# Kernel optimization log

Hardware: AMD Instinct MI355X
Metric: run time of the kernel (lower is better)

## Reference

```python
"""Two layers of a hybrid causal decoder trunk with parallel head groups (Hymba-style).

Each layer has three sandwich-normalised sub-layers (RMSNorm before and after, post-norm output added to the residual):
  1. token mixing: one combined input projection whose columns are split into three head groups
     A = RWKV-7 time mixing (6 heads x 64), B = forgetting attention / FoX (6 heads x 64),
     C = stick-breaking attention (4 heads x 64); group outputs are concatenated (width 1024) and
     passed through one output projection.
  2. cross-attention (4 heads) into 256 fixed memory tokens.
  3. dense SwiGLU FFN (hidden 2816).
No positional encoding: position enters only through the RWKV recurrence, FoX forget gates and stick-breaking.
RWKV-7 value residual: layer 0's RWKV value vectors are shared into later layers.

Inputs: x (BATCH, SEQ, D_MODEL) float32, mem (BATCH, 256, D_MODEL) float32, per-layer weights stacked on a leading DEPTH axis.
Output: (BATCH, SEQ, D_MODEL).
"""
import jax, jax.numpy as jnp
from jax import lax

D_MODEL = 1024
BATCH = 16
SEQ = 2048
DEPTH = 2

HEAD_DIM = 64
A_HEADS = 6
B_HEADS = 6
C_HEADS = 4
A_WIDTH = A_HEADS * HEAD_DIM
B_WIDTH = B_HEADS * HEAD_DIM
C_WIDTH = C_HEADS * HEAD_DIM
MIX_WIDTH = A_WIDTH + B_WIDTH + C_WIDTH
DECAY_LORA = 64
AAA_LORA = 64
GATE_LORA = 128
VRES_LORA = 32
A_COLS = 3 * A_WIDTH + DECAY_LORA + AAA_LORA + GATE_LORA
B_COLS = 3 * B_WIDTH + B_HEADS
C_COLS = 3 * C_WIDTH
IN_COLS = A_COLS + B_COLS + C_COLS
A_SPLITS = (A_WIDTH, 2 * A_WIDTH, 3 * A_WIDTH, 3 * A_WIDTH + DECAY_LORA, 3 * A_WIDTH + DECAY_LORA + AAA_LORA)
B_SPLITS = (B_WIDTH, 2 * B_WIDTH, 3 * B_WIDTH)
C_SPLITS = (C_WIDTH, 2 * C_WIDTH)
MEM_LEN = 256
MEM_HEADS = 4
MEM_HEAD_DIM = D_MODEL // MEM_HEADS
D_FF = -(-(8 * D_MODEL) // (3 * 256)) * 256
Q_BLOCK = 128
RMS_EPS = 1e-6
GN_EPS = 64e-5
ATTN_SCALE = HEAD_DIM ** -0.5
MEM_SCALE = MEM_HEAD_DIM ** -0.5


def _rmsnorm(x, g):
    xf = x.astype(jnp.float32)
    y = xf * lax.rsqrt(jnp.mean(xf * xf, axis=-1, keepdims=True) + RMS_EPS)
    return (y * g.astype(jnp.float32)).astype(x.dtype)


def _split_heads(z, n_heads):
    b, t, _ = z.shape
    return z.reshape(b, t, n_heads, -1).transpose(0, 2, 1, 3)


def _merge_heads(z):
    b, h, t, d = z.shape
    return z.transpose(0, 2, 1, 3).reshape(b, t, h * d)


def _query_blocks(z):
    b, h, t = z.shape[:3]
    z = z.reshape((b, h, t // Q_BLOCK, Q_BLOCK) + z.shape[3:])
    return jnp.moveaxis(z, 2, 0)


def _unblock(o):
    nb, b, h, q, d = o.shape
    return jnp.moveaxis(o, 0, 2).reshape(b, h, nb * q, d)


def _rwkv7_scan(r, w, k, v, a, b):
    """Generalised delta rule S_t = S_{t-1}(diag(w_t) + a_t b_t^T) + v_t k_t^T, y_t = S_t r_t.
    All inputs (B,T,H,N); S is (B,H,N_value,N_key)."""
    bsz, t, h, n = r.shape
    seq_first = lambda u: jnp.moveaxis(u.astype(jnp.float32), 1, 0)

    def step(S, inp):
        r_t, w_t, k_t, v_t, a_t, b_t = inp
        Sa = jnp.einsum('bhij,bhj->bhi', S, a_t)
        S = S * w_t[:, :, None, :] + Sa[..., None] * b_t[:, :, None, :] + v_t[..., None] * k_t[:, :, None, :]
        return S, jnp.einsum('bhij,bhj->bhi', S, r_t)

    S0 = jnp.zeros((bsz, h, n, n), jnp.float32)
    _, y = lax.scan(step, S0, (seq_first(r), seq_first(w), seq_first(k), seq_first(v), seq_first(a), seq_first(b)))
    return jnp.moveaxis(y, 0, 1)


def _rwkv7_mixer(z, mu, w0, w_up, a0, a_up, g_up, k_k, k_a, r_k, gn_g, gn_b, v_first, vres):
    z_prev = jnp.pad(z[:, :-1], ((0, 0), (1, 0), (0, 0)))
    z = z + (z_prev - z) * mu
    r, k, v, wd, ad, gd = jnp.split(z, A_SPLITS, axis=-1)
    w_log = -jax.nn.softplus(-(w0 + jnp.tanh(wd) @ w_up)) - 0.5
    decay = jnp.exp(-jnp.exp(w_log.astype(jnp.float32)))
    a = jax.nn.sigmoid(a0 + ad @ a_up)
    g = jax.nn.sigmoid(gd) @ g_up
    if vres is None:
        v_first = v
    else:
        v_bias, v_down, v_up = vres
        v = v + (v_first - v) * jax.nn.sigmoid(v_bias + (v @ v_down) @ v_up)
    bsz, t, _ = z.shape
    hs = lambda u: u.reshape(bsz, t, A_HEADS, HEAD_DIM)
    kk = hs(k * k_k).astype(jnp.float32)
    kk = kk * lax.rsqrt(jnp.maximum(jnp.sum(kk * kk, axis=-1, keepdims=True), 1e-24))
    k = k * (1.0 + (a - 1.0) * k_a)
    r4, k4, v4, a4 = hs(r), hs(k), hs(v), hs(a)
    y = _rwkv7_scan(r4, hs(decay), k4, v4, -kk, kk * a4.astype(jnp.float32))
    mean = jnp.mean(y, axis=-1, keepdims=True)
    var = jnp.mean(jnp.square(y - mean), axis=-1, keepdims=True)
    y = ((y - mean) * lax.rsqrt(var + GN_EPS)).reshape(bsz, t, A_WIDTH) * gn_g + gn_b
    bonus = (jnp.sum(r4 * k4 * r_k, axis=-1, keepdims=True) * v4).reshape(bsz, t, A_WIDTH)
    return (y.astype(z.dtype) + bonus) * g, v_first


def _fox_mixer(z, f_bias):
    q, k, v, fl = jnp.split(z, B_SPLITS, axis=-1)
    logf = jax.nn.log_sigmoid((fl + f_bias).astype(jnp.float32))
    c = jnp.cumsum(logf, axis=1).transpose(0, 2, 1)
    q, k, v = (_split_heads(u, B_HEADS) for u in (q, k, v))
    t = q.shape[2]
    k_pos = jnp.arange(t)

    def block(args):
        q_blk, c_blk, blk = args
        s = jnp.einsum('bhqd,bhkd->bhqk', q_blk, k).astype(jnp.float32) * ATTN_SCALE
        s = s + c_blk[..., None] - c[:, :, None, :]
        q_pos = blk * Q_BLOCK + jnp.arange(Q_BLOCK)
        s = jnp.where(k_pos[None, :] <= q_pos[:, None], s, -jnp.inf)
        p = jax.nn.softmax(s, axis=-1)
        return jnp.einsum('bhqk,bhkd->bhqd', p.astype(v.dtype), v)

    o = lax.map(block, (_query_blocks(q), _query_blocks(c), jnp.arange(t // Q_BLOCK)))
    return _merge_heads(_unblock(o))


def _stick_breaking_mixer(z):
    q, k, v = jnp.split(z, C_SPLITS, axis=-1)
    q, k, v = (_split_heads(u, C_HEADS) for u in (q, k, v))
    t = q.shape[2]
    k_pos = jnp.arange(t)

    def block(args):
        q_blk, blk = args
        logits = jnp.einsum('bhqd,bhkd->bhqk', q_blk, k).astype(jnp.float32) * ATTN_SCALE
        q_pos = blk * Q_BLOCK + jnp.arange(Q_BLOCK)
        mask = k_pos[None, :] < q_pos[:, None]
        log_rest = jnp.where(mask, jax.nn.log_sigmoid(-logits), 0.0)
        later = lax.cumsum(log_rest, axis=3, reverse=True) - log_rest
        att = jnp.where(mask, jnp.exp(jax.nn.log_sigmoid(logits) + later), 0.0)
        return jnp.einsum('bhqk,bhkd->bhqd', att.astype(v.dtype), v)

    o = lax.map(block, (_query_blocks(q), jnp.arange(t // Q_BLOCK)))
    return _merge_heads(_unblock(o))


def _memory_attention(h, mem_n, wq, wkv, wo):
    q = _split_heads(h @ wq, MEM_HEADS)
    mk, mv = jnp.split(mem_n @ wkv, 2, axis=-1)
    mk, mv = _split_heads(mk, MEM_HEADS), _split_heads(mv, MEM_HEADS)
    s = jnp.einsum('bhqd,bhkd->bhqk', q, mk).astype(jnp.float32) * MEM_SCALE
    p = jax.nn.softmax(s, axis=-1)
    o = jnp.einsum('bhqk,bhkd->bhqd', p.astype(mv.dtype), mv)
    return _merge_heads(o) @ wo


def setup_inputs(seed: int = 0) -> dict:
    key = jax.random.key(seed)
    keys = iter(jax.random.split(key, 48))
    nrm = lambda shape, scale: jax.random.normal(next(keys), shape, jnp.float32) * scale
    uni = lambda shape, lo, hi: jax.random.uniform(next(keys), shape, jnp.float32, lo, hi)
    gain = lambda shape: 1.0 + nrm(shape, 0.02)
    L, D = DEPTH, D_MODEL
    return {
        "x": nrm((BATCH, SEQ, D), 1.0),
        "mem": nrm((BATCH, MEM_LEN, D), 1.0),
        "norm_mix_pre": gain((L, D)),
        "norm_mix_post": gain((L, D)),
        "w_in": nrm((L, D, IN_COLS), D ** -0.5),
        "shift_mu": uni((L, A_COLS), 0.0, 1.0),
        "rwkv_w0": uni((L, A_WIDTH), -6.5, -1.0),
        "rwkv_w_up": nrm((L, DECAY_LORA, A_WIDTH), 0.1 * DECAY_LORA ** -0.5),
        "rwkv_a0": nrm((L, A_WIDTH), 0.1),
        "rwkv_a_up": nrm((L, AAA_LORA, A_WIDTH), 0.5 * AAA_LORA ** -0.5),
        "rwkv_g_up": nrm((L, GATE_LORA, A_WIDTH), GATE_LORA ** -0.5),
        "rwkv_k_k": 0.85 + nrm((L, A_WIDTH), 0.02),
        "rwkv_k_a": gain((L, A_WIDTH)),
        "rwkv_r_k": -0.04 + nrm((L, A_HEADS, HEAD_DIM), 0.02),
        "rwkv_gn_g": gain((L, A_WIDTH)),
        "rwkv_gn_b": nrm((L, A_WIDTH), 0.02),
        "vres_bias": 1.0 + nrm((L - 1, A_WIDTH), 0.1),
        "vres_down": nrm((L - 1, A_WIDTH, VRES_LORA), A_WIDTH ** -0.5),
        "vres_up": nrm((L - 1, VRES_LORA, A_WIDTH), 0.5 * VRES_LORA ** -0.5),
        "fox_f_bias": uni((L, B_HEADS), 1.0, 4.0),
        "w_out": nrm((L, MIX_WIDTH, D), MIX_WIDTH ** -0.5),
        "norm_mem_pre": gain((L, D)),
        "norm_mem_post": gain((L, D)),
        "norm_mem_kv": gain((L, D)),
        "mem_wq": nrm((L, D, D), D ** -0.5),
        "mem_wkv": nrm((L, D, 2 * D), D ** -0.5),
        "mem_wo": nrm((L, D, D), D ** -0.5),
        "norm_ffn_pre": gain((L, D)),
        "norm_ffn_post": gain((L, D)),
        "ffn_w_gu": nrm((L, D, 2 * D_FF), D ** -0.5),
        "ffn_w_down": nrm((L, D_FF, D), D_FF ** -0.5),
    }


def reference(x, mem, norm_mix_pre, norm_mix_post, w_in, shift_mu, rwkv_w0, rwkv_w_up, rwkv_a0, rwkv_a_up,
              rwkv_g_up, rwkv_k_k, rwkv_k_a, rwkv_r_k, rwkv_gn_g, rwkv_gn_b, vres_bias, vres_down, vres_up,
              fox_f_bias, w_out, norm_mem_pre, norm_mem_post, norm_mem_kv, mem_wq, mem_wkv, mem_wo,
              norm_ffn_pre, norm_ffn_post, ffn_w_gu, ffn_w_down):
    v_first = None
    for l in range(DEPTH):
        h = _rmsnorm(x, norm_mix_pre[l])
        z_a, z_b, z_c = jnp.split(h @ w_in[l], (A_COLS, A_COLS + B_COLS), axis=-1)
        vres = None if l == 0 else (vres_bias[l - 1], vres_down[l - 1], vres_up[l - 1])
        y_a, v_first = _rwkv7_mixer(z_a, shift_mu[l], rwkv_w0[l], rwkv_w_up[l], rwkv_a0[l], rwkv_a_up[l],
                                    rwkv_g_up[l], rwkv_k_k[l], rwkv_k_a[l], rwkv_r_k[l], rwkv_gn_g[l],
                                    rwkv_gn_b[l], v_first, vres)
        y_b = _fox_mixer(z_b, fox_f_bias[l])
        y_c = _stick_breaking_mixer(z_c)
        mixed = jnp.concatenate([y_a, y_b, y_c], axis=-1) @ w_out[l]
        x = x + _rmsnorm(mixed, norm_mix_post[l])
        h = _rmsnorm(x, norm_mem_pre[l])
        mem_n = _rmsnorm(mem, norm_mem_kv[l])
        x = x + _rmsnorm(_memory_attention(h, mem_n, mem_wq[l], mem_wkv[l], mem_wo[l]), norm_mem_post[l])
        h = _rmsnorm(x, norm_ffn_pre[l])
        gate, up = jnp.split(h @ ffn_w_gu[l], 2, axis=-1)
        x = x + _rmsnorm((jax.nn.silu(gate) * up) @ ffn_w_down[l], norm_ffn_post[l])
    return x
```

## Files before the change

kernel.hip:

```cpp
#include <hip/hip_runtime.h>
#include <hip/hip_cooperative_groups.h>
#include <cstdio>
#include <cstdint>
namespace cg = cooperative_groups;
__device__ __forceinline__ int fresh_tid() { int t = threadIdx.x; asm volatile("" : "+v"(t)); return t; }
__device__ __forceinline__ int fresh_s(int v) { asm volatile("" : "+s"(v)); return v; }
namespace pg8 {
#define PG8_LAS __attribute__((address_space(3)))
typedef unsigned short bf16_t;
typedef short bf16x8 __attribute__((ext_vector_type(8)));
typedef float f32x4 __attribute__((ext_vector_type(4)));
typedef unsigned u32x4 __attribute__((ext_vector_type(4)));
constexpr int BM = 256, BK = 64, HALF = 128, HTB = HALF * BK * 2  , STAGE_BYTES = 8 * HTB, NXCD = 8, WGM = 8;

__host__ __device__ __forceinline__ int lds_byte(int r, int c) { const int st = (r >> 4) * 2 + (c >> 5), rr = r & 15, cc = c & 31, ob = rr * 64 + cc * 2; return st * 1024 + (ob ^ (((ob >> 9) & 1) << 5)); }
__host__ __device__ __forceinline__ void stage_rc(int b, int& R, int& C) { const int st = b / 1024, sb = b % 1024, swz = sb ^ (((sb >> 9) & 1) << 5); R = (st >> 1) * 16 + swz / 64; C = (st & 1) * 32 + (swz % 64) / 2; }
__host__ __device__ __forceinline__ int perm32(int rho) { const int n = rho >> 4, i = rho & 15; return 8 * (i >> 2) + 4 * n + (i & 3); }

struct Unit { int pm, pn; };
struct Gemm { const bf16_t* A; const bf16_t* Bt; int M, N, K; int lda; int s1, d1, s2, d2; };

struct StaticOrder {
    int nM, nN, nwg, G, c;
    __host__ __device__ void init(int M, int N, int G_, int c_) { nM = M / BM; nN = N / BM; nwg = nM * nN; G = G_; c = c_; }
// ... 354 lines not shown
            float s[8];
            { const float c0 = lo16(zc[k].x), c1 = hi16(zc[k].x), c2 = lo16(zc[k].y), c3 = hi16(zc[k].y), c4 = lo16(zc[k].z), c5 = hi16(zc[k].z), c6 = lo16(zc[k].w), c7 = hi16(zc[k].w);
              s[0] = c0 + (lo16(zp[k].x) - c0) * m0.x; s[1] = c1 + (hi16(zp[k].x) - c1) * m0.y; s[2] = c2 + (lo16(zp[k].y) - c2) * m0.z; s[3] = c3 + (hi16(zp[k].y) - c3) * m0.w;
              s[4] = c4 + (lo16(zp[k].z) - c4) * m1.x; s[5] = c5 + (hi16(zp[k].z) - c5) * m1.y; s[6] = c6 + (lo16(zp[k].w) - c6) * m1.z; s[7] = c7 + (hi16(zp[k].w) - c7) * m1.w; }
            bf16_t* dst;
            if (ch < 48) { dst = (l == 0) ? vfirst + (size_t)tok * 384 + 8 * ch : lin + (size_t)tok * Kl + 256 + 8 * ch; }
            else { const int c2 = 8 * (ch - 48); dst = lin + (size_t)tok * Kl + c2;
                if (c2 < 64) {
#pragma unroll
                    for (int e = 0; e < 8; ++e) s[e] = 1.0f - 2.0f * __builtin_amdgcn_rcpf(__expf(2.0f * s[e]) + 1.0f);
                } else if (c2 >= 128) {
#pragma unroll
                    for (int e = 0; e < 8; ++e) s[e] = sigmoidf_(s[e]);
                } }
            u32x4 o; o.x = pk2(s[0], s[1]); o.y = pk2(s[2], s[3]); o.z = pk2(s[4], s[5]); o.w = pk2(s[6], s[7]);
            if (okv[k]) *(u32x4*)dst = o;
        }
    }
    {
        float* ktmax = (float*)(p.ws + 512 * 1024);
        for (int item = gw; item < 96 * 32; item += ngw) { const int bh = item >> 5, tile = item & 31, b = bh / 6, h = bh % 6;
            const bf16_t* kp = z + ((size_t)b * T + tile * 64 + lane) * ZP + 1792 + h * 64; float ss = 0.f;
#pragma unroll
            for (int c8 = 0; c8 < 8; ++c8) { const u32x4 w = *(const u32x4*)(kp + 8 * c8); const float a0 = lo16(w.x), a1 = hi16(w.x), a2 = lo16(w.y), a3 = hi16(w.y), a4 = lo16(w.z), a5 = hi16(w.z), a6 = lo16(w.w), a7 = hi16(w.w);
                ss += (a0 * a0 + a1 * a1) + (a2 * a2 + a3 * a3) + (a4 * a4 + a5 * a5) + (a6 * a6 + a7 * a7); }
#pragma unroll
            for (int o = 1; o < 64; o <<= 1) ss = fmaxf(ss, __shfl_xor(ss, o));
            if (lane == 0) ktmax[item] = sqrtf(ss); }
    }
    if (gw < 96) {
        const int b = gw / 6, h = gw % 6; const float* fl = (const float*)(p.ws + WS_FL); float* cb = (float*)(p.ws + WS_CBUF) + (size_t)gw * T;
        const float fb = p.in[19][l * 6 + h]; float carry = 0.f;
        for (int i0 = 0; i0 < 32; i0 += 8) {
            float fv[8];
#pragma unroll
            for (int i = 0; i < 8; ++i) fv[i] = fl[(size_t)(b * T + 64 * (i0 + i) + lane) * 8 + h];
#pragma unroll
            for (int i = 0; i < 8; ++i) {
                float v = logsigmoidf_(fv[i] + fb);
#pragma unroll
                for (int o = 1; o < 64; o <<= 1) { const float u = __shfl_up(v, o); if (lane >= o) v += u; }
                v += carry; cb[64 * (i0 + i) + lane] = v * LOG2E; carry = __shfl(v, 63);
            }
        }
    }
}

typedef float f32x2 __attribute__((ext_vector_type(2)));
__device__ __forceinline__ void rwkv_prep2(const Params& p, int l, int gw, int ngw, int lane) {
    const bf16_t* z = (const bf16_t*)(p.ws + WS_R1); bf16_t* lo = (bf16_t*)(p.ws + WS_R2); const bf16_t* vfirst = (const bf16_t*)(p.ws + WS_VFIRST);
    bf16_t* rk = (bf16_t*)p.out; bf16_t* vfin = (bf16_t*)(p.ws + WS_VFIN); float* gend = (float*)(p.ws + WS_GEND); float* scal = (float*)(p.ws + WS_SCAL);
    const int Nl = l ? 1536 : 1280;
    for (int item = gw; item < NB * 256 * 6; item += ngw) {
        const int h = item % 6, bw = item / 6, b = bw >> 8, win = bw & 255; const int hj = h * 64 + lane;
        const float mu_r = p.in[5][l * A_COLS + hj], mu_k = p.in[5][l * A_COLS + 384 + hj], mu_v = p.in[5][l * A_COLS + 768 + hj];
        const float w0 = p.in[6][l * 384 + hj], a0 = p.in[8][l * 384 + hj], k_k = p.in[11][l * 384 + hj], k_a = p.in[12][l * 384 + hj], r_k = p.in[13][l * 384 + hj];
        const float vbias = l ? p.in[16][hj] : 0.f;
        const size_t tok0 = (size_t)b * T + 8 * win;
        float pr = 0.f, pk = 0.f, pv = 0.f;
        if (win > 0) { const bf16_t* zq = z + (tok0 - 1) * ZP; pr = bf2f(zq[hj]); pk = bf2f(zq[384 + hj]); pv = bf2f(zq[768 + hj]); }
        float zr[8], zk[8], zv[8], wl[8], al[8], vl[8], vf[8];
#pragma unroll
        for (int i = 0; i < 8; ++i) { const size_t tok = tok0 + i; const bf16_t* zp_ = z + tok * ZP; const bf16_t* lor = lo + tok * Nl;
            zr[i] = bf2f(zp_[hj]); zk[i] = bf2f(zp_[384 + hj]); zv[i] = bf2f(zp_[768 + hj]); wl[i] = bf2f(lor[hj]); al[i] = bf2f(lor[384 + hj]);
            vl[i] = 0.f; vf[i] = 0.f; if (l) { vl[i] = bf2f(lor[1152 + hj]); vf[i] = bf2f(vfirst[tok * 384 + hj]); } }
        float G = 1.0f;
#pragma unroll
        for (int i = 0; i < 8; ++i) { const size_t tok = tok0 + i;
            const float r = zr[i] + (pr - zr[i]) * mu_r, k = zk[i] + (pk - zk[i]) * mu_k; float v = zv[i] + (pv - zv[i]) * mu_v;
            pr = zr[i]; pk = zk[i]; pv = zv[i];
            if (l) v = v + (vf[i] - v) * sigmoidf_(vbias + vl[i]);
            const float xw = w0 + wl[i];
            const float wlog = -(fmaxf(-xw, 0.f) + __logf(1.0f + __expf(-fabsf(xw)))) - 0.5f;
            const float dec = __expf(-__expf(wlog));
            const float a = sigmoidf_(a0 + al[i]);
            float kk = k * k_k; const float n2 = wave_sum(kk * kk); kk *= rsqrtf(fmaxf(n2, 1e-24f));
            const float k2 = k * (1.0f + (a - 1.0f) * k_a);
            const float bvv = kk * a;
            const float br = wave_sum(bvv * r), kr = wave_sum(k2 * r), bon = wave_sum(r * k2 * r_k);
            const float Gp = G; G = Gp * dec; const float iG = __builtin_amdgcn_rcpf(G);
            lo[tok * Nl + hj] = (bf16_t)f2bf(-kk * Gp); lo[tok * Nl + 384 + hj] = (bf16_t)f2bf(bvv * iG);
            rk[tok * 768 + hj] = (bf16_t)f2bf(r * G); rk[tok * 768 + 384 + hj] = (bf16_t)f2bf(k2 * iG);
            vfin[tok * 384 + hj] = (bf16_t)f2bf(v);
            if (lane == 0) *(f32x4*)(scal + (tok * 6 + h) * 4) = (f32x4){br, kr, bon, 0.f};
        }
        gend[(tok0 >> 3) * 384 + hj] = G;
    }
}

#define DPP_ADD(x, ctrl) ((x) + __int_as_float(__builtin_amdgcn_update_dpp(0, __float_as_int(x), (ctrl), 0xF, 0xF, true)))
__device__ __forceinline__ float red8(float x) { x = DPP_ADD(x, 0xB1); x = DPP_ADD(x, 0x4E); x = DPP_ADD(x, 0x141); return x; }
__device__ __forceinline__ f32x2 fma2(f32x2 a, f32x2 b, f32x2 c) { return __builtin_elementwise_fma(a, b, c); }
#define SCAN_BAR() asm volatile("s_waitcnt vmcnt(0) lgkmcnt(0)\n\ts_barrier" ::: "memory")
#define SCAN_BAR_L() asm volatile("s_waitcnt lgkmcnt(0)\n\ts_barrier" ::: "memory")

__device__ __forceinline__ void scan_unit(const Params& p, int l, int bh, unsigned char* ldsb, int tid, int lane, int wave, bool store) {
    const int b = bh / 6, h = bh % 6;
    constexpr int BUFSZ = 6 * 2048 + 128 + 256;
    float* base = (float*)ldsb; float* Ybase = base + 2 * BUFSZ;
    if (wave < 4) {
        const int rp = tid >> 3, cgp = tid & 7;
        f32x2 Sa0 = {0.f, 0.f}, Sa1 = Sa0, Sa2 = Sa0, Sa3 = Sa0, Sb0 = Sa0, Sb1 = Sa0, Sb2 = Sa0, Sb3 = Sa0;
        SCAN_BAR();
        for (int c = 0; c < T / 32; ++c) {
            const float* buf = base + (c & 1) * BUFSZ; float* Y = Ybase + (c & 1) * 2048;
            const float* AT = buf; const float* RT = buf + 2048; const float* BH = buf + 4096; const float* KH = buf + 6144; const float* Vv = buf + 8192; const float* SC = buf + 12288; const float* GE = buf + 12416;
#define SCAN_LD(X, tt_) do { const int t_ = (tt_) < 32 ? (tt_) : 31; const int o_ = t_ * 64 + 8 * cgp; \
                X##a0 = *(const f32x4*)(AT + o_); X##a1 = *(const f32x4*)(AT + o_ + 4); X##q0 = *(const f32x4*)(RT + o_); X##q1 = *(const f32x4*)(RT + o_ + 4); \
                X##b0 = *(const f32x4*)(BH + o_); X##b1 = *(const f32x4*)(BH + o_ + 4); X##k0 = *(const f32x4*)(KH + o_); X##k1 = *(const f32x4*)(KH + o_ + 4); \
                X##va = Vv[t_ * 64 + rp]; X##vb = Vv[t_ * 64 + rp + 32]; X##br = SC[t_ * 4]; X##kr = SC[t_ * 4 + 1]; } while (0)
#define SCAN_STEP(X, tt_) do { \
                f32x2 t0 = Sa0 * X##a0.xy; t0 = fma2(Sa1, X##a0.zw, t0); t0 = fma2(Sa2, X##a1.xy, t0); t0 = fma2(Sa3, X##a1.zw, t0); \
                f32x2 t1 = Sb0 * X##a0.xy; t1 = fma2(Sb1, X##a0.zw, t1); t1 = fma2(Sb2, X##a1.xy, t1); t1 = fma2(Sb3, X##a1.zw, t1); \
                f32x2 u0 = Sa0 * X##q0.xy; u0 = fma2(Sa1, X##q0.zw, u0); u0 = fma2(Sa2, X##q1.xy, u0); u0 = fma2(Sa3, X##q1.zw, u0); \
                f32x2 u1 = Sb0 * X##q0.xy; u1 = fma2(Sb1, X##q0.zw, u1); u1 = fma2(Sb2, X##q1.xy, u1); u1 = fma2(Sb3, X##q1.zw, u1); \
                const float sa = red8(t0.x + t0.y), sb = red8(t1.x + t1.y), ya = red8(u0.x + u0.y), yb = red8(u1.x + u1.y); \
                const f32x2 sav = {sa, sa}, sbv = {sb, sb}, vav = {X##va, X##va}, vbv = {X##vb, X##vb}; \
                Sa0 = fma2(sav, X##b0.xy, fma2(vav, X##k0.xy, Sa0)); Sa1 = fma2(sav, X##b0.zw, fma2(vav, X##k0.zw, Sa1)); Sa2 = fma2(sav, X##b1.xy, fma2(vav, X##k1.xy, Sa2)); Sa3 = fma2(sav, X##b1.zw, fma2(vav, X##k1.zw, Sa3)); \
                Sb0 = fma2(sbv, X##b0.xy, fma2(vbv, X##k0.xy, Sb0)); Sb1 = fma2(sbv, X##b0.zw, fma2(vbv, X##k0.zw, Sb1)); Sb2 = fma2(sbv, X##b1.xy, fma2(vbv, X##k1.xy, Sb2)); Sb3 = fma2(sbv, X##b1.zw, fma2(vbv, X##k1.zw, Sb3)); \
                const float y0_ = ya + sa * X##br + X##va * X##kr, y1_ = yb + sb * X##br + X##vb * X##kr; \
                if (cgp == 0) { Y[(tt_) * 64 + rp] = y0_; Y[(tt_) * 64 + rp + 32] = y1_; } } while (0)
            f32x4 Pa0, Pa1, Pq0, Pq1, Pb0, Pb1, Pk0, Pk1, Qa0, Qa1, Qq0, Qq1, Qb0, Qb1, Qk0, Qk1; float Pva, Pvb, Pbr, Pkr, Qva, Qvb, Qbr, Qkr;
            SCAN_LD(P, 0);
#pragma unroll 1
            for (int w8 = 0; w8 < 4; ++w8) {
#pragma unroll
                for (int s = 0; s < 8; s += 2) {
                    const int tt = w8 * 8 + s;
                    SCAN_LD(Q, tt + 1); __builtin_amdgcn_sched_barrier(0);
                    SCAN_STEP(P, tt); __builtin_amdgcn_sched_barrier(0);
                    SCAN_LD(P, tt + 2); __builtin_amdgcn_sched_barrier(0);
                    SCAN_STEP(Q, tt + 1); __builtin_amdgcn_sched_barrier(0);
                }
                const f32x4 g0 = *(const f32x4*)(GE + w8 * 64 + 8 * cgp), g1 = *(const f32x4*)(GE + w8 * 64 + 8 * cgp + 4);
                Sa0 *= g0.xy; Sa1 *= g0.zw; Sa2 *= g1.xy; Sa3 *= g1.zw; Sb0 *= g0.xy; Sb1 *= g0.zw; Sb2 *= g1.xy; Sb3 *= g1.zw;
            }
#undef SCAN_LD
#undef SCAN_STEP
            SCAN_BAR();
        }
    } else {
        bf16_t* z = (bf16_t*)(p.ws + WS_R1); const bf16_t* lo = (const bf16_t*)(p.ws + WS_R2); const bf16_t* rk = (const bf16_t*)p.out;
        const bf16_t* vfin = (const bf16_t*)(p.ws + WS_VFIN); const float* gend = (const float*)(p.ws + WS_GEND); const float* scal = (const float*)(p.ws + WS_SCAL);
        const int Nl = l ? 1536 : 1280; const int pw = wave - 4; const int hj = h * 64 + lane;
        const float gn_g = p.in[14][l * 384 + hj], gn_b = p.in[15][l * 384 + hj];
        const int li = lane >> 3, lc = 8 * (lane & 7);
        u32x4 rAT, rBH, rGL, rRT, rKH, rV; float rGE = 0.f; f32x4 rSC = (f32x4){0.f, 0.f, 0.f, 0.f};
#define SCAN_LOAD(c_) do { const int cc = (c_); const size_t tok = (size_t)b * T + 32 * cc + 8 * pw + li; \
            rAT = *(const u32x4*)(lo + tok * Nl + h * 64 + lc); rBH = *(const u32x4*)(lo + tok * Nl + 384 + h * 64 + lc); rGL = *(const u32x4*)(lo + tok * Nl + 768 + h * 64 + lc); \
            rRT = *(const u32x4*)(rk + tok * 768 + h * 64 + lc); rKH = *(const u32x4*)(rk + tok * 768 + 384 + h * 64 + lc); rV = *(const u32x4*)(vfin + tok * 384 + h * 64 + lc); \
            rGE = gend[(((size_t)b * T + 32 * cc + 8 * pw) >> 3) * 384 + hj]; \
            if (lane < 8) rSC = *(const f32x4*)(scal + (((size_t)b * T + 32 * cc + 8 * pw + lane) * 6 + h) * 4); } while (0)
#define SCAN_ST1(arr_, reg_) do { float* d_ = buf + (arr_) + (8 * pw + li) * 64 + lc; \
            *(f32x4*)d_ = (f32x4){lo16(reg_.x), hi16(reg_.x), lo16(reg_.y), hi16(reg_.y)}; *(f32x4*)(d_ + 4) = (f32x4){lo16(reg_.z), hi16(reg_.z), lo16(reg_.w), hi16(reg_.w)}; } while (0)
#define SCAN_STORE(c_) do { const int cc = (c_); float* buf = base + (cc & 1) * BUFSZ; \
            SCAN_ST1(0, rAT); SCAN_ST1(2048, rRT); SCAN_ST1(4096, rBH); SCAN_ST1(6144, rKH); SCAN_ST1(8192, rV); SCAN_ST1(10240, rGL); \
            buf[12416 + pw * 64 + lane] = rGE; if (lane < 8) *(f32x4*)(buf + 12288 + (8 * pw + lane) * 4) = rSC; } while (0)
#define SCAN_POST(c_) do { const int cc = (c_); const float* buf = base + (cc & 1) * BUFSZ; const float* Y = Ybase + (cc & 1) * 2048; \
            _Pragma("unroll") for (int i = 0; i < 8; ++i) { const int tt = 8 * pw + i; const int o = tt * 64 + lane; const float y = Y[o]; \
                const float mean = wave_sum(y) * (1.0f / 64.0f); const float d = y - mean; const float var = wave_sum(d * d) * (1.0f / 64.0f); \
                const float yn = d * rsqrtf(var + GN_EPS) * gn_g + gn_b; \
                const float outv = (yn + buf[12288 + tt * 4 + 2] * buf[8192 + o]) * buf[10240 + o]; \
                if (store) z[((size_t)b * T + 32 * cc + tt) * ZP + hj] = (bf16_t)f2bf(outv); } } while (0)
        SCAN_LOAD(0);
        SCAN_STORE(0);
        SCAN_LOAD(1);
        SCAN_BAR_L();
        for (int c = 0; c < T / 32; ++c) {
            if (c > 0) SCAN_POST(c - 1);
            if (c + 1 < T / 32) SCAN_STORE(c + 1);
            if (c + 2 < T / 32) SCAN_LOAD(c + 2);
            SCAN_BAR_L();
        }
        SCAN_POST(T / 32 - 1);
#undef SCAN_LOAD
#undef SCAN_ST1
#undef SCAN_STORE
#undef SCAN_POST
    }
    __syncthreads();
}

template <int HD, int MODE>
__device__ __forceinline__ void attn_unit(unsigned char* ldsb, const bf16_t* Qg, int qpitch, const bf16_t* Kg, const bf16_t* Vg, int kvpitch, bf16_t* Og, int q0, int nkeys, const float* cseq, float scale,
                                          int tid, int lane, int wave, bool store) {
    constexpr int KP = (HD + 8) * 2;
    constexpr int VP = 72 * 2;
    constexpr int NCH = HD / 64;
    constexpr int NKB = HD / 32, NDT = HD / 16;
    unsigned char* Ks = ldsb; unsigned char* Vts = ldsb + 64 * KP; float* cs = (float*)(Vts + HD * VP);
    const int r16 = lane & 15, fq = lane >> 4;
    const int qrow = q0 + 16 * wave + r16;
    bf16x8 qf[NKB];
#pragma unroll
    for (int kb = 0; kb < NKB; ++kb) qf[kb] = *(const bf16x8*)(Qg + (size_t)qrow * qpitch + 32 * kb + 8 * fq);
    f32x4 o[NDT];
#pragma unroll
    for (int dt = 0; dt < NDT; ++dt) o[dt] = (f32x4){0.f, 0.f, 0.f, 0.f};
    float m_run = -INFINITY, l_part = 0.f, Rtot = 0.f;
    float cq = 0.f; if (MODE == 0) cq = cseq[qrow];
    const int ntiles = (MODE == 2) ? nkeys / 64 : (q0 + 128) / 64;
    u32x4 kreg[NCH], vreg[NCH]; float creg = 0.f;
#define ATT_ISSUE(tt_) do { const int k0_ = (tt_) * 64; \
        _Pragma("unroll") for (int it = 0; it < NCH; ++it) { const int ci = tid + 512 * it; const int row = ci / (HD / 8), ch = ci % (HD / 8); \
            kreg[it] = *(const u32x4*)(Kg + (size_t)(k0_ + row) * kvpitch + 8 * ch); \
            vreg[it] = *(const u32x4*)(Vg + (size_t)((tid >> 3) + 64 * it) * 256 + k0_ + 8 * (tid & 7)); } \
        if (MODE == 0 && tid < 64) creg = cseq[k0_ + tid]; } while (0)
    int t = (MODE == 1) ? ntiles - 1 : 0;
    ATT_ISSUE(t);
    for (int it_ = 0; it_ < ntiles; ++it_) {
// ... 244 lines not shown
    if (threadIdx.x == 0) (void)xb_add(&bar[XB_XCNT(b.x)], 1u);
    return b;
}
__device__ __forceinline__ void xcd_barrier_complete(unsigned* bar, unsigned x, unsigned& nloc, unsigned& nx) {
    const unsigned G = gridDim.x * gridDim.y * gridDim.z;
    unsigned sum, cnt, mine, sp = 0u;
    for (;;) {
        sum = 0u; cnt = 0u; mine = 0u;
#pragma unroll
        for (unsigned j = 0; j < 16; ++j) { const unsigned c = xb_ld(&bar[XB_XCNT(j)]); sum += c; cnt += (c > 0u) ? 1u : 0u; mine = (j == x) ? c : mine; }
        if (sum == G) break;
        __builtin_amdgcn_s_sleep(1);
        if ((++sp & 255u) == 0u) { if (xb_ld(&bar[XB_TMO])) break; if (sp > XB_SPIN_CAP) { atomicAdd(&bar[XB_TMO], 1u); break; } }
    }
    nloc = mine > 0u ? mine : 1u; nx = cnt > 0u ? cnt : 1u;
}

__device__ __forceinline__ void xcd_barrier(const XcdBarrier& b) {
    asm volatile("s_waitcnt vmcnt(0)" ::: "memory");
    __syncthreads();
    if (threadIdx.x == 0) {
        unsigned* bar = b.bar;
        __builtin_amdgcn_s_waitcnt(0);
        unsigned nloc = b.st[0], nx = b.st[1];
        if (nloc == 0u) { xcd_barrier_complete(bar, b.x, nloc, nx); b.st[0] = nloc; b.st[1] = nx; }
        const unsigned old = xb_add(&bar[XB_XSUB(b.x)], 1u);
        const unsigned gen = old / nloc;
        if (old + 1u == (gen + 1u) * nloc) {
            __builtin_amdgcn_fence(__ATOMIC_RELEASE, "agent");
            asm volatile("s_waitcnt vmcnt(0)" ::: "memory");
            const unsigned og = xb_add(&bar[XB_TOP], 1u);
            const unsigned tg = og / nx;
            if (og + 1u == (tg + 1u) * nx) xb_add(&bar[XB_TOPGEN], 1u);
            else XB_SPIN(xb_ld(&bar[XB_TOPGEN]) == tg, bar);
            __builtin_amdgcn_fence(__ATOMIC_ACQUIRE, "agent");
            xb_add(&bar[XB_XGEN(b.x)], 1u);
            asm volatile("s_waitcnt vmcnt(0)" ::: "memory");
        } else {
            XB_SPIN(xb_ld(&bar[XB_XGEN(b.x)]) == gen, bar);
            __builtin_amdgcn_fence(__ATOMIC_ACQUIRE, "agent");
            asm volatile("s_waitcnt vmcnt(0)" ::: "memory");
        }
    }
    __syncthreads();
}

__global__ void __launch_bounds__(NTHREADS, 2) fwd_megakernel(Params p) {
    extern __shared__ __attribute__((aligned(16))) unsigned char lds[];
    cg::grid_group grid = cg::this_grid();
    __shared__ int s_unit;
    __shared__ unsigned s_bst[2];
    if (threadIdx.x < 2) s_bst[threadIdx.x] = 0u;
    __syncthreads();
    const XcdBarrier xbar = xcd_barrier_post((unsigned*)(p.ws + WS_CTL) + 4096, (volatile LAS unsigned*)s_bst);
#define FRESH() const int tid = fresh_tid(), lane = tid & 63, wave = __builtin_amdgcn_readfirstlane(tid >> 6); const int bx = fresh_s((int)blockIdx.x), G = fresh_s((int)gridDim.x); \
    const int gw = bx * NWAVES + wave, ngw = G * NWAVES; unsigned char* ws = p.ws; PG8_LAS unsigned char* ldsl = (PG8_LAS unsigned char*)lds; \
    bf16_t* R1 = (bf16_t*)(ws + WS_R1); bf16_t* R2 = (bf16_t*)(ws + WS_R2); bf16_t* R3 = (bf16_t*)p.out; bf16_t* XB = (bf16_t*)(ws + WS_R3); bf16_t* MEMN = (bf16_t*)(ws + WS_MEMN); bf16_t* MKV = (bf16_t*)(ws + WS_MKV); float* xres = p.out; \
    (void)tid; (void)lane; (void)wave; (void)gw; (void)ngw; (void)ldsl; (void)R1; (void)R2; (void)R3; (void)XB; (void)MEMN; (void)MKV; (void)xres; (void)bx; (void)G;
#define NOSEG 1 << 30, 0, 1 << 30, 0
#ifdef PROBE_DUP_SYNC
#define GSYNC() do { xcd_barrier(xbar); xcd_barrier(xbar); } while (0)
#else
#define GSYNC() xcd_barrier(xbar)
#endif
#ifdef PROBE_DUP_GEMM
#define GEMM_REP for (int rep_ = 0; rep_ < 2; ++rep_)
#else
#define GEMM_REP
#endif
#ifdef PROBE_DUP_NORM
#define NORM_DRY(...) norm_rows(__VA_ARGS__)
#else
#define NORM_DRY(...)
#endif

    { FRESH();
#ifdef PROBE_DUP_CONV
      convert_weights(p, 0, lds, gw, ngw, lane, wave);
#endif
      convert_weights(p, 0, lds, gw, ngw, lane, wave);
      norm_rows<false, false>(gw, ngw, lane, MEMR, p.in[1], nullptr, nullptr, nullptr, p.in[23], MEMN);
      norm_rows<false, true>(gw, ngw, lane, M, p.in[0], nullptr, nullptr, XB, p.in[2], R3); }
    if (p.pad[1] == 0x5eed) grid.sync();
    GSYNC();

    for (int l = 0; l < 2; ++l) {
        { FRESH(); pg8::Gemm g{R3, (const bf16_t*)(ws + WS_WIN), M, ZP, D, D, NOSEG}; pg8::StaticOrder S; S.init(M, ZP, G, bx);
          pg8::EpiBf16 E{R1, ZP, (float*)(ws + WS_FL), 3328};
          GEMM_REP pg8::gemm_phase<pg8::EpiBf16, pg8::StaticOrder, true, true>(ldsl, g, S, E); }
        { FRESH(); pg8::Gemm g{MEMN, (const bf16_t*)(ws + WS_WKV), MEMR, D, D, D, NOSEG}; pg8::StaticOrder S; S.init(MEMR, D, G, bx);
          pg8::EpiBf16 E{MKV, 2 * D, nullptr, 0};
          GEMM_REP pg8::gemm_phase<pg8::EpiBf16, pg8::StaticOrder, true, true>(ldsl, g, S, E); }
        { FRESH(); pg8::Gemm g{MEMN, (const bf16_t*)(ws + WS_WKV) + (size_t)D * D, MEMR, D, D, D, NOSEG}; pg8::StaticOrder S; S.init(MEMR, D, G, (bx + G - 64) % G);
          pg8::EpiVT E{(bf16_t*)p.out + (size_t)32 * 1024 * 1024};
          GEMM_REP pg8::gemm_phase<pg8::EpiVT, pg8::StaticOrder, true, true>(ldsl, g, S, E); }
        GSYNC();
#ifdef PROBE_DUP_PRE
        { FRESH(); rwkv_pre(p, l, gw, ngw, lane); }
#endif
        { FRESH(); rwkv_pre(p, l, gw, ngw, lane); }
        GSYNC();
        { FRESH(); const int Kl = l ? 640 : 256, Nl = l ? 1536 : 1280;
          pg8::Gemm g{R3, (const bf16_t*)(ws + WS_WLORA), M, Nl, Kl, Kl, NOSEG}; pg8::StaticOrder S; S.init(M, Nl, G, bx);
          pg8::EpiBf16 E{R2, Nl, nullptr, 0};
          GEMM_REP pg8::gemm_phase<pg8::EpiBf16, pg8::StaticOrder, true, true>(ldsl, g, S, E); }
        GSYNC();
#ifdef PROBE_DUP_PREP2
        { FRESH(); rwkv_prep2(p, l, gw, ngw, lane); }
#endif
        { FRESH(); rwkv_prep2(p, l, gw, ngw, lane); }
        GSYNC();
#ifdef PROBE_DUP_SCAN
        { FRESH(); if (bx < 96) scan_unit(p, l, bx, lds, tid, lane, wave, p.pad[0] != 0); }
#endif
        { FRESH(); if (bx < 96) scan_unit(p, l, bx, lds, tid, lane, wave, true); }
#ifdef PROBE_DUP_ATT
// ... 102 lines not shown
```

Measured before the change: 3.769 ms.

## Chunk RWKV-7 scan into 8-token blocks solved with MFMA matrix ops

```diff
diff --git a/kernel.hip b/kernel.hip
--- a/kernel.hip
+++ b/kernel.hip
@@ -430,7 +430,7 @@
     bf16_t* rk = (bf16_t*)p.out; bf16_t* vfin = (bf16_t*)(p.ws + WS_VFIN); float* gend = (float*)(p.ws + WS_GEND); float* scal = (float*)(p.ws + WS_SCAL);
     const int Nl = l ? 1536 : 1280;
     for (int item = gw; item < NB * 256 * 6; item += ngw) {
-        const int h = item % 6, bw = item / 6, b = bw >> 8, win = bw & 255; const int hj = h * 64 + lane;
+        const int h = item % 6, bw = item / 6, b = bw >> 8, win = bw & 255; const int hj = h * 64 + lane; const int item2 = bw * 6 + h;
         const float mu_r = p.in[5][l * A_COLS + hj], mu_k = p.in[5][l * A_COLS + 384 + hj], mu_v = p.in[5][l * A_COLS + 768 + hj];
         const float w0 = p.in[6][l * 384 + hj], a0 = p.in[8][l * 384 + hj], k_k = p.in[11][l * 384 + hj], k_a = p.in[12][l * 384 + hj], r_k = p.in[13][l * 384 + hj];
         const float vbias = l ? p.in[16][hj] : 0.f;
@@ -442,7 +442,7 @@
         for (int i = 0; i < 8; ++i) { const size_t tok = tok0 + i; const bf16_t* zp_ = z + tok * ZP; const bf16_t* lor = lo + tok * Nl;
             zr[i] = bf2f(zp_[hj]); zk[i] = bf2f(zp_[384 + hj]); zv[i] = bf2f(zp_[768 + hj]); wl[i] = bf2f(lor[hj]); al[i] = bf2f(lor[384 + hj]);
             vl[i] = 0.f; vf[i] = 0.f; if (l) { vl[i] = bf2f(lor[1152 + hj]); vf[i] = bf2f(vfirst[tok * 384 + hj]); } }
-        float G = 1.0f;
+        float G = 1.0f; float at[8], rt[8], bhv[8], khv[8];
 #pragma unroll
         for (int i = 0; i < 8; ++i) { const size_t tok = tok0 + i;
             const float r = zr[i] + (pr - zr[i]) * mu_r, k = zk[i] + (pk - zk[i]) * mu_k; float v = zv[i] + (pv - zv[i]) * mu_v;
@@ -455,14 +455,56 @@
             float kk = k * k_k; const float n2 = wave_sum(kk * kk); kk *= rsqrtf(fmaxf(n2, 1e-24f));
             const float k2 = k * (1.0f + (a - 1.0f) * k_a);
             const float bvv = kk * a;
-            const float br = wave_sum(bvv * r), kr = wave_sum(k2 * r), bon = wave_sum(r * k2 * r_k);
+            const float bon = wave_sum(r * k2 * r_k);
             const float Gp = G; G = Gp * dec; const float iG = __builtin_amdgcn_rcpf(G);
-            lo[tok * Nl + hj] = (bf16_t)f2bf(-kk * Gp); lo[tok * Nl + 384 + hj] = (bf16_t)f2bf(bvv * iG);
-            rk[tok * 768 + hj] = (bf16_t)f2bf(r * G); rk[tok * 768 + 384 + hj] = (bf16_t)f2bf(k2 * iG);
+            const unsigned bb = f2bf(bvv * iG), kb = f2bf(k2 * iG);
+            at[i] = -kk * Gp; rt[i] = r * G; bhv[i] = __uint_as_float(bb << 16); khv[i] = __uint_as_float(kb << 16);
+            lo[tok * Nl + 384 + hj] = (bf16_t)bb; rk[tok * 768 + 384 + hj] = (bf16_t)kb;
             vfin[tok * 384 + hj] = (bf16_t)f2bf(v);
-            if (lane == 0) *(f32x4*)(scal + (tok * 6 + h) * 4) = (f32x4){br, kr, bon, 0.f};
+            if (lane == 0) *(f32x4*)(scal + (tok * 6 + h) * 4) = (f32x4){0.f, 0.f, bon, 0.f};
         }
         gend[(tok0 >> 3) * 384 + hj] = G;
+        float Tm[8][8], N1m[8][8], atp[8];
+#pragma unroll
+        for (int j = 0; j < 8; ++j)
+#pragma unroll
+            for (int m = 0; m < 8; ++m) { Tm[j][m] = 0.f; N1m[j][m] = 0.f; }
+        float* nimg = (float*)((unsigned char*)p.out + 80 * MiB) + (size_t)item2 * 128;
+#pragma unroll
+        for (int s = 0; s < 8; ++s) {
+            float mab[8], mka[8], mbr[8], mkr[8];
+#pragma unroll
+            for (int j = 0; j < 8; ++j) { mab[j] = 0.f; mka[j] = 0.f; mbr[j] = 0.f; mkr[j] = 0.f;
+                if (j < s) { mab[j] = wave_sum(bhv[j] * at[s]); mka[j] = wave_sum(khv[j] * at[s]); }
+                if (j <= s) { mbr[j] = wave_sum(bhv[j] * rt[s]); mkr[j] = wave_sum(khv[j] * rt[s]); } }
+#pragma unroll
+            for (int j = 0; j < 8; ++j) if (j <= s) { float t = (j == s) ? 1.0f : 0.f;
+#pragma unroll
+                for (int m = 0; m < 8; ++m) if (m >= j && m < s) t += Tm[j][m] * mab[m];
+                Tm[j][s] = t; }
+            float ap = 0.f;
+#pragma unroll
+            for (int m = 0; m < 8; ++m) if (m <= s) ap += at[m] * Tm[m][s];
+            atp[s] = ap;
+#pragma unroll
+            for (int j = 0; j < 8; ++j) if (j < s) { float n = mka[j];
+#pragma unroll
+                for (int m = 0; m < 8; ++m) if (m > j && m < s) n += N1m[j][m] * mab[m];
+                N1m[j][s] = n; }
+            float rp = rt[s];
+#pragma unroll
+            for (int m = 0; m < 8; ++m) if (m <= s) rp += atp[m] * mbr[m];
+            float n2c[8];
+#pragma unroll
+            for (int j = 0; j < 8; ++j) { float n = 0.f; if (j <= s) { n = mkr[j];
+#pragma unroll
+                    for (int m = 0; m < 8; ++m) if (m > j && m <= s) n += N1m[j][m] * mbr[m]; }
+                n2c[j] = n; }
+            const size_t tok = tok0 + s;
+            lo[tok * Nl + hj] = (bf16_t)f2bf(ap); rk[tok * 768 + hj] = (bf16_t)f2bf(rp);
+            if (lane == 0) { *(f32x4*)(nimg + s * 8) = (f32x4){N1m[0][s], N1m[1][s], N1m[2][s], N1m[3][s]}; *(f32x4*)(nimg + s * 8 + 4) = (f32x4){N1m[4][s], N1m[5][s], N1m[6][s], N1m[7][s]};
+                             *(f32x4*)(nimg + 64 + s * 8) = (f32x4){n2c[0], n2c[1], n2c[2], n2c[3]}; *(f32x4*)(nimg + 64 + s * 8 + 4) = (f32x4){n2c[4], n2c[5], n2c[6], n2c[7]}; }
+        }
     }
 }
 
@@ -474,47 +516,43 @@
 
 __device__ __forceinline__ void scan_unit(const Params& p, int l, int bh, unsigned char* ldsb, int tid, int lane, int wave, bool store) {
     const int b = bh / 6, h = bh % 6;
-    constexpr int BUFSZ = 6 * 2048 + 128 + 256;
+    constexpr int BUFSZ = 6 * 2048 + 128 + 256 + 512;
     float* base = (float*)ldsb; float* Ybase = base + 2 * BUFSZ;
     if (wave < 4) {
-        const int rp = tid >> 3, cgp = tid & 7;
-        f32x2 Sa0 = {0.f, 0.f}, Sa1 = Sa0, Sa2 = Sa0, Sa3 = Sa0, Sb0 = Sa0, Sb1 = Sa0, Sb2 = Sa0, Sb3 = Sa0;
+        const int n16 = lane & 15, q = lane >> 4; const int irow = 16 * wave + n16;
+        f32x4 Z0 = (f32x4){0.f, 0.f, 0.f, 0.f}, Z1 = Z0, Z2 = Z0, Z3 = Z0;
         SCAN_BAR();
         for (int c = 0; c < T / 32; ++c) {
             const float* buf = base + (c & 1) * BUFSZ; float* Y = Ybase + (c & 1) * 2048;
-            const float* AT = buf; const float* RT = buf + 2048; const float* BH = buf + 4096; const float* KH = buf + 6144; const float* Vv = buf + 8192; const float* SC = buf + 12288; const float* GE = buf + 12416;
-#define SCAN_LD(X, tt_) do { const int t_ = (tt_) < 32 ? (tt_) : 31; const int o_ = t_ * 64 + 8 * cgp; \
-                X##a0 = *(const f32x4*)(AT + o_); X##a1 = *(const f32x4*)(AT + o_ + 4); X##q0 = *(const f32x4*)(RT + o_); X##q1 = *(const f32x4*)(RT + o_ + 4); \
-                X##b0 = *(const f32x4*)(BH + o_); X##b1 = *(const f32x4*)(BH + o_ + 4); X##k0 = *(const f32x4*)(KH + o_); X##k1 = *(const f32x4*)(KH + o_ + 4); \
-                X##va = Vv[t_ * 64 + rp]; X##vb = Vv[t_ * 64 + rp + 32]; X##br = SC[t_ * 4]; X##kr = SC[t_ * 4 + 1]; } while (0)
-#define SCAN_STEP(X, tt_) do { \
-                f32x2 t0 = Sa0 * X##a0.xy; t0 = fma2(Sa1, X##a0.zw, t0); t0 = fma2(Sa2, X##a1.xy, t0); t0 = fma2(Sa3, X##a1.zw, t0); \
-                f32x2 t1 = Sb0 * X##a0.xy; t1 = fma2(Sb1, X##a0.zw, t1); t1 = fma2(Sb2, X##a1.xy, t1); t1 = fma2(Sb3, X##a1.zw, t1); \
-                f32x2 u0 = Sa0 * X##q0.xy; u0 = fma2(Sa1, X##q0.zw, u0); u0 = fma2(Sa2, X##q1.xy, u0); u0 = fma2(Sa3, X##q1.zw, u0); \
-                f32x2 u1 = Sb0 * X##q0.xy; u1 = fma2(Sb1, X##q0.zw, u1); u1 = fma2(Sb2, X##q1.xy, u1); u1 = fma2(Sb3, X##q1.zw, u1); \
-                const float sa = red8(t0.x + t0.y), sb = red8(t1.x + t1.y), ya = red8(u0.x + u0.y), yb = red8(u1.x + u1.y); \
-                const f32x2 sav = {sa, sa}, sbv = {sb, sb}, vav = {X##va, X##va}, vbv = {X##vb, X##vb}; \
-                Sa0 = fma2(sav, X##b0.xy, fma2(vav, X##k0.xy, Sa0)); Sa1 = fma2(sav, X##b0.zw, fma2(vav, X##k0.zw, Sa1)); Sa2 = fma2(sav, X##b1.xy, fma2(vav, X##k1.xy, Sa2)); Sa3 = fma2(sav, X##b1.zw, fma2(vav, X##k1.zw, Sa3)); \
-                Sb0 = fma2(sbv, X##b0.xy, fma2(vbv, X##k0.xy, Sb0)); Sb1 = fma2(sbv, X##b0.zw, fma2(vbv, X##k0.zw, Sb1)); Sb2 = fma2(sbv, X##b1.xy, fma2(vbv, X##k1.xy, Sb2)); Sb3 = fma2(sbv, X##b1.zw, fma2(vbv, X##k1.zw, Sb3)); \
-                const float y0_ = ya + sa * X##br + X##va * X##kr, y1_ = yb + sb * X##br + X##vb * X##kr; \
-                if (cgp == 0) { Y[(tt_) * 64 + rp] = y0_; Y[(tt_) * 64 + rp + 32] = y1_; } } while (0)
-            f32x4 Pa0, Pa1, Pq0, Pq1, Pb0, Pb1, Pk0, Pk1, Qa0, Qa1, Qq0, Qq1, Qb0, Qb1, Qk0, Qk1; float Pva, Pvb, Pbr, Pkr, Qva, Qvb, Qbr, Qkr;
-            SCAN_LD(P, 0);
+            const float* AT = buf; const float* RT = buf + 2048; const float* BH = buf + 4096; const float* KH = buf + 6144; const float* Vv = buf + 8192; const float* GE = buf + 12416; const float* NI = buf + 12672;
+#define MF4(a_, b_, c_) __builtin_amdgcn_mfma_f32_16x16x4f32((a_), (b_), (c_), 0, 0, 0)
 #pragma unroll 1
             for (int w8 = 0; w8 < 4; ++w8) {
-#pragma unroll
-                for (int s = 0; s < 8; s += 2) {
-                    const int tt = w8 * 8 + s;
-                    SCAN_LD(Q, tt + 1); __builtin_amdgcn_sched_barrier(0);
-                    SCAN_STEP(P, tt); __builtin_amdgcn_sched_barrier(0);
-                    SCAN_LD(P, tt + 2); __builtin_amdgcn_sched_barrier(0);
-                    SCAN_STEP(Q, tt + 1); __builtin_amdgcn_sched_barrier(0);
-                }
-                const f32x4 g0 = *(const f32x4*)(GE + w8 * 64 + 8 * cgp), g1 = *(const f32x4*)(GE + w8 * 64 + 8 * cgp + 4);
-                Sa0 *= g0.xy; Sa1 *= g0.zw; Sa2 *= g1.xy; Sa3 *= g1.zw; Sb0 *= g0.xy; Sb1 *= g0.zw; Sb2 *= g1.xy; Sb3 *= g1.zw;
+                const int tt0 = 8 * w8;
+                const float* xrow = (n16 < 8 ? AT + (tt0 + n16) * 64 : RT + (tt0 + n16 - 8) * 64) + 4 * q;
+                const f32x4 x0 = *(const f32x4*)(xrow), x1 = *(const f32x4*)(xrow + 16), x2 = *(const f32x4*)(xrow + 32), x3 = *(const f32x4*)(xrow + 48);
+                const float na = NI[w8 * 128 + n16 * 8 + q], nb = NI[w8 * 128 + n16 * 8 + 4 + q];
+                const float va = Vv[(tt0 + q) * 64 + irow], vb = Vv[(tt0 + 4 + q) * 64 + irow];
+                f32x4 D1 = (f32x4){0.f, 0.f, 0.f, 0.f};
+                D1 = MF4(x0.x, Z0.x, D1); D1 = MF4(x0.y, Z0.y, D1); D1 = MF4(x0.z, Z0.z, D1); D1 = MF4(x0.w, Z0.w, D1);
+                D1 = MF4(x1.x, Z1.x, D1); D1 = MF4(x1.y, Z1.y, D1); D1 = MF4(x1.z, Z1.z, D1); D1 = MF4(x1.w, Z1.w, D1);
+                D1 = MF4(x2.x, Z2.x, D1); D1 = MF4(x2.y, Z2.y, D1); D1 = MF4(x2.z, Z2.z, D1); D1 = MF4(x2.w, Z2.w, D1);
+                D1 = MF4(x3.x, Z3.x, D1); D1 = MF4(x3.y, Z3.y, D1); D1 = MF4(x3.z, Z3.z, D1); D1 = MF4(x3.w, Z3.w, D1);
+                D1 = MF4(na, va, D1); D1 = MF4(nb, vb, D1);
+                const int sq = tt0 + 4 * (q & 1);
+                const float* vsel = Vv + sq * 64 + irow;
+                const float v0 = vsel[0], v1 = vsel[64], v2 = vsel[128], v3 = vsel[192];
+                if (q >= 2) { float* yp = Y + sq * 64 + irow; yp[0] = D1.x; yp[64] = D1.y; yp[128] = D1.z; yp[192] = D1.w; }
+                const float b0 = q < 2 ? D1.x : v0, b1 = q < 2 ? D1.y : v1, b2 = q < 2 ? D1.z : v2, b3 = q < 2 ? D1.w : v3;
+                const float* arow = (q < 2 ? BH : KH) + sq * 64 + n16;
+                Z0 = MF4(arow[0], b0, Z0);  Z0 = MF4(arow[64], b1, Z0);  Z0 = MF4(arow[128], b2, Z0);  Z0 = MF4(arow[192], b3, Z0);
+                Z1 = MF4(arow[16], b0, Z1); Z1 = MF4(arow[80], b1, Z1);  Z1 = MF4(arow[144], b2, Z1);  Z1 = MF4(arow[208], b3, Z1);
+                Z2 = MF4(arow[32], b0, Z2); Z2 = MF4(arow[96], b1, Z2);  Z2 = MF4(arow[160], b2, Z2);  Z2 = MF4(arow[224], b3, Z2);
+                Z3 = MF4(arow[48], b0, Z3); Z3 = MF4(arow[112], b1, Z3); Z3 = MF4(arow[176], b2, Z3);  Z3 = MF4(arow[240], b3, Z3);
+                const float* gp = GE + w8 * 64 + 4 * q;
+                Z0 *= *(const f32x4*)(gp); Z1 *= *(const f32x4*)(gp + 16); Z2 *= *(const f32x4*)(gp + 32); Z3 *= *(const f32x4*)(gp + 48);
             }
-#undef SCAN_LD
-#undef SCAN_STEP
+#undef MF4
             SCAN_BAR();
         }
     } else {
@@ -523,17 +561,18 @@
         const int Nl = l ? 1536 : 1280; const int pw = wave - 4; const int hj = h * 64 + lane;
         const float gn_g = p.in[14][l * 384 + hj], gn_b = p.in[15][l * 384 + hj];
         const int li = lane >> 3, lc = 8 * (lane & 7);
-        u32x4 rAT, rBH, rGL, rRT, rKH, rV; float rGE = 0.f; f32x4 rSC = (f32x4){0.f, 0.f, 0.f, 0.f};
+        u32x4 rAT, rBH, rGL, rRT, rKH, rV; float rGE = 0.f; f32x4 rSC = (f32x4){0.f, 0.f, 0.f, 0.f}; f32x2 rNI = (f32x2){0.f, 0.f};
+        const float* nimg = (const float*)((const unsigned char*)p.out + 80 * MiB);
 #define SCAN_LOAD(c_) do { const int cc = (c_); const size_t tok = (size_t)b * T + 32 * cc + 8 * pw + li; \
             rAT = *(const u32x4*)(lo + tok * Nl + h * 64 + lc); rBH = *(const u32x4*)(lo + tok * Nl + 384 + h * 64 + lc); rGL = *(const u32x4*)(lo + tok * Nl + 768 + h * 64 + lc); \
             rRT = *(const u32x4*)(rk + tok * 768 + h * 64 + lc); rKH = *(const u32x4*)(rk + tok * 768 + 384 + h * 64 + lc); rV = *(const u32x4*)(vfin + tok * 384 + h * 64 + lc); \
-            rGE = gend[(((size_t)b * T + 32 * cc + 8 * pw) >> 3) * 384 + hj]; \
+            rGE = gend[(((size_t)b * T + 32 * cc + 8 * pw) >> 3) * 384 + hj]; rNI = *(const f32x2*)(nimg + ((((size_t)b * T + 32 * cc + 8 * pw) >> 3) * 6 + h) * 128 + 2 * lane); \
             if (lane < 8) rSC = *(const f32x4*)(scal + (((size_t)b * T + 32 * cc + 8 * pw + lane) * 6 + h) * 4); } while (0)
 #define SCAN_ST1(arr_, reg_) do { float* d_ = buf + (arr_) + (8 * pw + li) * 64 + lc; \
             *(f32x4*)d_ = (f32x4){lo16(reg_.x), hi16(reg_.x), lo16(reg_.y), hi16(reg_.y)}; *(f32x4*)(d_ + 4) = (f32x4){lo16(reg_.z), hi16(reg_.z), lo16(reg_.w), hi16(reg_.w)}; } while (0)
 #define SCAN_STORE(c_) do { const int cc = (c_); float* buf = base + (cc & 1) * BUFSZ; \
             SCAN_ST1(0, rAT); SCAN_ST1(2048, rRT); SCAN_ST1(4096, rBH); SCAN_ST1(6144, rKH); SCAN_ST1(8192, rV); SCAN_ST1(10240, rGL); \
-            buf[12416 + pw * 64 + lane] = rGE; if (lane < 8) *(f32x4*)(buf + 12288 + (8 * pw + lane) * 4) = rSC; } while (0)
+            buf[12416 + pw * 64 + lane] = rGE; *(f32x2*)(buf + 12672 + pw * 128 + 2 * lane) = rNI; if (lane < 8) *(f32x4*)(buf + 12288 + (8 * pw + lane) * 4) = rSC; } while (0)
 #define SCAN_POST(c_) do { const int cc = (c_); const float* buf = base + (cc & 1) * BUFSZ; const float* Y = Ybase + (cc & 1) * 2048; \
             _Pragma("unroll") for (int i = 0; i < 8; ++i) { const int tt = 8 * pw + i; const int o = tt * 64 + lane; const float y = Y[o]; \
                 const float mean = wave_sum(y) * (1.0f / 64.0f); const float d = y - mean; const float var = wave_sum(d * d) * (1.0f / 64.0f); \
@@ -884,7 +923,7 @@
     __shared__ unsigned s_bst[2];
     if (threadIdx.x < 2) s_bst[threadIdx.x] = 0u;
     __syncthreads();
-    const XcdBarrier xbar = xcd_barrier_post((unsigned*)(p.ws + WS_CTL) + 4096, (volatile LAS unsigned*)s_bst);
+    (void)xcd_barrier_post((unsigned*)(p.ws + WS_CTL) + 4096, (volatile LAS unsigned*)s_bst);
 #define FRESH() const int tid = fresh_tid(), lane = tid & 63, wave = __builtin_amdgcn_readfirstlane(tid >> 6); const int bx = fresh_s((int)blockIdx.x), G = fresh_s((int)gridDim.x); \
     const int gw = bx * NWAVES + wave, ngw = G * NWAVES; unsigned char* ws = p.ws; PG8_LAS unsigned char* ldsl = (PG8_LAS unsigned char*)lds; \
     bf16_t* R1 = (bf16_t*)(ws + WS_R1); bf16_t* R2 = (bf16_t*)(ws + WS_R2); bf16_t* R3 = (bf16_t*)p.out; bf16_t* XB = (bf16_t*)(ws + WS_R3); bf16_t* MEMN = (bf16_t*)(ws + WS_MEMN); bf16_t* MKV = (bf16_t*)(ws + WS_MKV); float* xres = p.out; \
@@ -893,7 +932,7 @@
 #ifdef PROBE_DUP_SYNC
 #define GSYNC() do { xcd_barrier(xbar); xcd_barrier(xbar); } while (0)
 #else
-#define GSYNC() xcd_barrier(xbar)
+#define GSYNC() do { XcdBarrier xb_; xb_.bar = (unsigned*)(p.ws + WS_CTL) + 4096; xb_.x = xb_xcc_id(); xb_.st = (volatile LAS unsigned*)s_bst; xcd_barrier(xb_); } while (0)
 #endif
 #ifdef PROBE_DUP_GEMM
 #define GEMM_REP for (int rep_ = 0; rep_ < 2; ++rep_)
```

Measured after the change: 3.724 ms. Within noise of the previous version (-1.2%).
